# Optimization experiments

Hardware: AMD Instinct MI355X
Metric: run time of the kernel (lower is better)

## Reference

```python
"""Hybrid bidirectional encoder trunk, DEPTH layers.

Every layer (macaron):
  x = x + 1/2 * SwiGLU_1(RMSNorm(x))
  x = x + Mixer_l(RMSNorm(x))
  x = x + 1/2 * SwiGLU_2(RMSNorm(x))
Even layers: Mixer = W_out[ shortconv_A || GQA_B ] from one combined input projection.
  A: B * conv3( C * h ) (centred depthwise width-3 conv over positions).
  B: grouped-query attention, per-head RMS-normalised q/k, 2-D axial rotary
     (row = t // GRID_W, col = t % GRID_W), bidirectional, 128-query blocks.
Odd layers: Mixer = W_out[ pool_C || sgu_D ] from one combined input projection.
  C: four channel groups, centred window mean (radius 1,2,4,8) minus token,
     cumulative-sum form, per-group linear map, per-channel scale.
  D: gMLP spatial gating in 128-position chunks: u * (W_s norm(v) + b).
Final RMSNorm.
Input x: (BATCH, SEQ, D_MODEL) float32. Output: (BATCH, SEQ, D_MODEL).
"""
import jax, jax.numpy as jnp
from jax import lax


D_MODEL = 1024
BATCH = 16
SEQ = 2048
DEPTH = 4

GRID_W = 64
HEAD_DIM = 64
N_Q_HEADS = 8
N_KV_HEADS = 2
Q_PER_KV = N_Q_HEADS // N_KV_HEADS
ATTN_WIDTH = N_Q_HEADS * HEAD_DIM
KV_WIDTH = N_KV_HEADS * HEAD_DIM
ROPE_THETA = 10000.0
Q_BLOCK = 128
CONV_WIDTH = D_MODEL // 2
POOL_WINDOWS = (2, 4, 8, 16)
N_POOL_GROUPS = 4
POOL_WIDTH = D_MODEL // 2
POOL_GROUP = POOL_WIDTH // N_POOL_GROUPS
SGU_WIDTH = D_MODEL // 2
N_SGU_GROUPS = 4
SGU_GROUP = SGU_WIDTH // N_SGU_GROUPS
SGU_CHUNK = 128
D_FF = 2816
EPS = 1e-6
EVEN_IN = 3 * CONV_WIDTH + ATTN_WIDTH + 2 * KV_WIDTH
EVEN_SPLITS = (CONV_WIDTH, 2 * CONV_WIDTH, 3 * CONV_WIDTH,
               3 * CONV_WIDTH + ATTN_WIDTH, 3 * CONV_WIDTH + ATTN_WIDTH + KV_WIDTH)
EVEN_MIX = CONV_WIDTH + ATTN_WIDTH
ODD_IN = POOL_WIDTH + 2 * SGU_WIDTH
ODD_SPLITS = (POOL_WIDTH, POOL_WIDTH + SGU_WIDTH)
ODD_MIX = POOL_WIDTH + SGU_WIDTH


def rms_norm(x, g):
    xf = x.astype(jnp.float32)
    y = xf * lax.rsqrt(jnp.mean(xf * xf, axis=-1, keepdims=True) + EPS)
    return (y * g.astype(jnp.float32)).astype(x.dtype)


def swiglu(x, w_in, w_out):
    g, u = jnp.split(x @ w_in, 2, axis=-1)
    return (jax.nn.silu(g) * u) @ w_out


def axial_rope_tables(seq):
    rows = seq // GRID_W
    r_idx, c_idx = jnp.meshgrid(jnp.arange(rows), jnp.arange(GRID_W), indexing='ij')
    r_idx = r_idx.reshape(-1).astype(jnp.float32)
    c_idx = c_idx.reshape(-1).astype(jnp.float32)
    n_freq = HEAD_DIM // 4
    inv = ROPE_THETA ** (-jnp.arange(n_freq, dtype=jnp.float32) / n_freq)
    ang = jnp.concatenate([r_idx[:, None] * inv, c_idx[:, None] * inv], axis=-1)
    return jnp.cos(ang), jnp.sin(ang)


def apply_rope(x, cos, sin):
    b, s, h, d = x.shape
    xf = x.astype(jnp.float32).reshape(b, s, h, d // 2, 2)
    x0, x1 = xf[..., 0], xf[..., 1]
    c = cos[None, :, None, :]
    sn = sin[None, :, None, :]
    out = jnp.stack([x0 * c - x1 * sn, x0 * sn + x1 * c], axis=-1)
    return out.reshape(b, s, h, d).astype(x.dtype)


def blocked_gqa(q, k, v):
    b, s, _, _ = q.shape
    nblk = s // Q_BLOCK
    qb = q.reshape(b, nblk, Q_BLOCK, N_KV_HEADS, Q_PER_KV, HEAD_DIM).transpose(1, 0, 2, 3, 4, 5)
    scale = HEAD_DIM ** -0.5

    def one_block(qi):
        sc = jnp.einsum('bqkgd,bskd->bkgqs', qi, k).astype(jnp.float32) * scale
        p = jax.nn.softmax(sc, axis=-1).astype(v.dtype)
        return jnp.einsum('bkgqs,bskd->bqkgd', p, v)

    o = lax.map(one_block, qb)
    return o.transpose(1, 0, 2, 3, 4, 5).reshape(b, s, ATTN_WIDTH)


def short_conv(h, w):
    hp = jnp.pad(h, ((0, 0), (1, 1), (0, 0)))
    return hp[:, :-2] * w[0] + hp[:, 1:-1] * w[1] + hp[:, 2:] * w[2]


def even_mixer(h, w_in, conv_w, q_g, k_g, w_out, cos, sin):
    b, s, _ = h.shape
    gate_b, gate_c, hc, q, k, v = jnp.split(h @ w_in, list(EVEN_SPLITS), axis=-1)
    a_out = gate_b * short_conv(gate_c * hc, conv_w)
    q = apply_rope(rms_norm(q.reshape(b, s, N_Q_HEADS, HEAD_DIM), q_g), cos, sin)
    k = apply_rope(rms_norm(k.reshape(b, s, N_KV_HEADS, HEAD_DIM), k_g), cos, sin)
    v = v.reshape(b, s, N_KV_HEADS, HEAD_DIM)
    b_out = blocked_gqa(q, k, v)
    return jnp.concatenate([a_out, b_out], axis=-1) @ w_out


def multiscale_pool(p):
    b, s, _ = p.shape
    pf = p.astype(jnp.float32)
    cs = jnp.concatenate([jnp.zeros((b, 1, POOL_WIDTH), jnp.float32), jnp.cumsum(pf, axis=1)], axis=1)
    t = jnp.arange(s)
    outs = []
    for gi, w in enumerate(POOL_WINDOWS):
        r = w // 2
        lo = jnp.maximum(t - r, 0)
        hi = jnp.minimum(t + r, s - 1)
        sl = slice(gi * POOL_GROUP, (gi + 1) * POOL_GROUP)
        csg = cs[:, :, sl]
        win = csg[:, hi + 1] - csg[:, lo]
        cnt = (hi - lo + 1).astype(jnp.float32)[None, :, None]
        outs.append(win / cnt - pf[:, :, sl])
    return jnp.concatenate(outs, axis=-1).astype(p.dtype)


def chunked_sgu(u, v, norm_g, w_s, b_s):
    b, s, _ = u.shape
    v = rms_norm(v, norm_g)
    n = s // SGU_CHUNK
    vc = v.reshape(b, n, SGU_CHUNK, N_SGU_GROUPS, SGU_GROUP)
    mixed = jnp.einsum('gpq,bnqgc->bnpgc', w_s, vc) + b_s.T[None, None, :, :, None]
    return u * mixed.reshape(b, s, SGU_WIDTH)


def odd_mixer(h, w_in, pool_w, pool_scale, sgu_norm, sgu_w, sgu_b, w_out):
    b, s, _ = h.shape
    p, u, v = jnp.split(h @ w_in, list(ODD_SPLITS), axis=-1)
    pooled = multiscale_pool(p).reshape(b, s, N_POOL_GROUPS, POOL_GROUP)
    c_out = jnp.einsum('bsgc,gcd->bsgd', pooled, pool_w).reshape(b, s, POOL_WIDTH) * pool_scale
    d_out = chunked_sgu(jax.nn.gelu(u), jax.nn.gelu(v), sgu_norm, sgu_w, sgu_b)
    return jnp.concatenate([c_out, d_out], axis=-1) @ w_out


def setup_inputs(seed: int = 0) -> dict:
    key = jax.random.key(seed)
    ks = jax.random.split(key, 24)
    n_even = (DEPTH + 1) // 2
    n_odd = DEPTH // 2
    f32 = jnp.float32

    def nrm(k, shape, scale):
        return jax.random.normal(k, shape, f32) * scale

    def gain(k, shape):
        return 1.0 + 0.02 * jax.random.normal(k, shape, f32)

    return {
        'x': jax.random.normal(ks[0], (BATCH, SEQ, D_MODEL), f32),
        'ffn1_norm': gain(ks[1], (DEPTH, D_MODEL)),
        'ffn1_w_in': nrm(ks[2], (DEPTH, D_MODEL, 2 * D_FF), D_MODEL ** -0.5),
        'ffn1_w_out': nrm(ks[3], (DEPTH, D_FF, D_MODEL), D_FF ** -0.5),
        'mix_norm': gain(ks[4], (DEPTH, D_MODEL)),
        'ffn2_norm': gain(ks[5], (DEPTH, D_MODEL)),
        'ffn2_w_in': nrm(ks[6], (DEPTH, D_MODEL, 2 * D_FF), D_MODEL ** -0.5),
        'ffn2_w_out': nrm(ks[7], (DEPTH, D_FF, D_MODEL), D_FF ** -0.5),
        'ev_w_in': nrm(ks[8], (n_even, D_MODEL, EVEN_IN), D_MODEL ** -0.5),
        'ev_conv_w': nrm(ks[9], (n_even, 3, CONV_WIDTH), 3 ** -0.5),
        'ev_q_norm': gain(ks[10], (n_even, HEAD_DIM)),
        'ev_k_norm': gain(ks[11], (n_even, HEAD_DIM)),
        'ev_w_out': nrm(ks[12], (n_even, EVEN_MIX, D_MODEL), EVEN_MIX ** -0.5),
        'od_w_in': nrm(ks[13], (n_odd, D_MODEL, ODD_IN), D_MODEL ** -0.5),
        'od_pool_w': nrm(ks[14], (n_odd, N_POOL_GROUPS, POOL_GROUP, POOL_GROUP), POOL_GROUP ** -0.5),
        'od_pool_scale': 1.0 + 0.1 * jax.random.normal(ks[15], (n_odd, POOL_WIDTH), f32),
        'od_sgu_norm': gain(ks[16], (n_odd, SGU_WIDTH)),
        'od_sgu_w': nrm(ks[17], (n_odd, N_SGU_GROUPS, SGU_CHUNK, SGU_CHUNK), SGU_CHUNK ** -0.5),
        'od_sgu_b': 1.0 + 0.01 * jax.random.normal(ks[18], (n_odd, N_SGU_GROUPS, SGU_CHUNK), f32),
        'od_w_out': nrm(ks[19], (n_odd, ODD_MIX, D_MODEL), ODD_MIX ** -0.5),
        'final_norm': gain(ks[20], (D_MODEL,)),
    }


def reference(x, ffn1_norm, ffn1_w_in, ffn1_w_out, mix_norm, ffn2_norm, ffn2_w_in, ffn2_w_out,
              ev_w_in, ev_conv_w, ev_q_norm, ev_k_norm, ev_w_out,
              od_w_in, od_pool_w, od_pool_scale, od_sgu_norm, od_sgu_w, od_sgu_b, od_w_out,
              final_norm):
    s = x.shape[1]
    cos, sin = axial_rope_tables(s)
    for layer in range(DEPTH):
        x = x + 0.5 * swiglu(rms_norm(x, ffn1_norm[layer]), ffn1_w_in[layer], ffn1_w_out[layer])
        h = rms_norm(x, mix_norm[layer])
        j = layer // 2
        if layer % 2 == 0:
            x = x + even_mixer(h, ev_w_in[j], ev_conv_w[j], ev_q_norm[j], ev_k_norm[j], ev_w_out[j], cos, sin)
        else:
            x = x + odd_mixer(h, od_w_in[j], od_pool_w[j], od_pool_scale[j], od_sgu_norm[j],
                              od_sgu_w[j], od_sgu_b[j], od_w_out[j])
        x = x + 0.5 * swiglu(rms_norm(x, ffn2_norm[layer]), ffn2_w_in[layer], ffn2_w_out[layer])
    return rms_norm(x, final_norm)
```

## Files before the change

kernel.hip:

```cpp
#include <hip/hip_runtime.h>
#include <hip/hip_cooperative_groups.h>
#include <hip/hip_bf16.h>
#include <cstdio>
#include <cstdint>
#include <cmath>
namespace pg8 {
#define PG8_LAS __attribute__((address_space(3)))
typedef unsigned short bf16_t;
typedef short bf16x8 __attribute__((ext_vector_type(8)));
typedef float f32x4 __attribute__((ext_vector_type(4)));
typedef unsigned u32x4 __attribute__((ext_vector_type(4)));
constexpr int BM = 256, BK = 64, HALF = 128, HTB = HALF * BK * 2  , STAGE_BYTES = 8 * HTB, NXCD = 8, WGM = 8;

__host__ __device__ __forceinline__ int lds_byte(int r, int c) { const int st = (r >> 4) * 2 + (c >> 5), rr = r & 15, cc = c & 31, ob = rr * 64 + cc * 2; return st * 1024 + (ob ^ (((ob >> 9) & 1) << 5)); }
__host__ __device__ __forceinline__ void stage_rc(int b, int& R, int& C) { const int st = b / 1024, sb = b % 1024, swz = sb ^ (((sb >> 9) & 1) << 5); R = (st >> 1) * 16 + swz / 64; C = (st & 1) * 32 + (swz % 64) / 2; }
__host__ __device__ __forceinline__ int perm32(int rho) { const int n = rho >> 4, i = rho & 15; return 8 * (i >> 2) + 4 * n + (i & 3); }

struct Unit { int pm, pn; };
struct Gemm { const bf16_t* A; const bf16_t* Bt; int M, N, K; };

struct StaticOrder {
    int nM, nN, nwg, G, c;
    __host__ __device__ void init(int M, int N, int G_, int c_) { nM = M / BM; nN = N / BM; nwg = nM * nN; G = G_; c = c_; }
    __host__ __device__ bool next(int i, Unit& u) const {
        const long L = (long)i * G + c; if (L >= nwg) return false;
        int wgid = (int)L; { const int q = nwg / NXCD, r = nwg % NXCD, xcd = wgid % NXCD, off = wgid / NXCD; wgid = (xcd < r ? xcd * (q + 1) : r * (q + 1) + (xcd - r) * q) + off; }
        const int nig = WGM * nN, gid = wgid / nig, fm = gid * WGM, gsz = (nM - fm) < WGM ? (nM - fm) : WGM;
        u.pm = fm + ((wgid % nig) % gsz); u.pn = (wgid % nig) / gsz; return true;
    }
    __device__ __forceinline__ void a_ready(const Unit&) const {}
    __device__ __forceinline__ void done(const Unit&) const {}
};
__device__ __forceinline__ unsigned cvt_pk_bf16(float lo, float hi) { unsigned r; asm volatile("v_cvt_pk_bf16_f32 %0, %1, %2" : "=v"(r) : "v"(lo), "v"(hi)); return r; }
typedef float f32x2 __attribute__((ext_vector_type(2)));
__device__ __forceinline__ float row_rs(const float* ssq, int row) { const f32x4 p = *(const f32x4*)(ssq + 4 * (size_t)row); return __builtin_amdgcn_rsqf(((p[0] + p[1]) + (p[2] + p[3])) * (1.0f / 1024.0f) + 1e-6f); }
__device__ __forceinline__ float silu_f(float g) { return g * __builtin_amdgcn_rcpf(1.0f + __builtin_amdgcn_exp2f(-1.4426950408889634f * g)); }
struct EpiSwiGLU {
    static constexpr bool PERM = true, AFTER_DRAIN = false;
    bf16_t* O; int ldc; const float* ssq;
    __device__ __forceinline__ void operator()(const f32x4 (&acc)[2][2][4][2], const Unit& u, int wr, int wc, int fr, int fq) const {
        const int row0 = u.pm * BM + wr * 64 + fr, col0 = u.pn * HALF + wc * 32 + 8 * fq;
#pragma unroll
        for (int ai = 0; ai < 2; ++ai)
#pragma unroll
            for (int m = 0; m < 4; ++m) { const int row = row0 + ai * HALF + m * 16; const float rs = row_rs(ssq, row);
                const f32x4 g0 = acc[ai][0][m][0] * rs, g1 = acc[ai][0][m][1] * rs, u0 = acc[ai][1][m][0] * rs, u1 = acc[ai][1][m][1] * rs;
                u32x4 w; w.x = cvt_pk_bf16(silu_f(g0[0]) * u0[0], silu_f(g0[1]) * u0[1]); w.y = cvt_pk_bf16(silu_f(g0[2]) * u0[2], silu_f(g0[3]) * u0[3]);
                w.z = cvt_pk_bf16(silu_f(g1[0]) * u1[0], silu_f(g1[1]) * u1[1]); w.w = cvt_pk_bf16(silu_f(g1[2]) * u1[2], silu_f(g1[3]) * u1[3]);
                *(u32x4*)(O + (size_t)row * ldc + col0) = w; }
    }
};
struct EpiRowScale {
    static constexpr bool PERM = true, AFTER_DRAIN = false;
    bf16_t* O; int ldc; const float* ssq;
    __device__ __forceinline__ void operator()(const f32x4 (&acc)[2][2][4][2], const Unit& u, int wr, int wc, int fr, int fq) const {
        const int row0 = u.pm * BM + wr * 64 + fr, col0 = u.pn * BM + wc * 32 + 8 * fq;
#pragma unroll
        for (int ai = 0; ai < 2; ++ai)
#pragma unroll
            for (int m = 0; m < 4; ++m) { const int row = row0 + ai * HALF + m * 16; const float rs = row_rs(ssq, row); bf16_t* rowp = O + (size_t)row * ldc + col0;
#pragma unroll
                for (int bj = 0; bj < 2; ++bj) { const f32x4 v0 = acc[ai][bj][m][0] * rs, v1 = acc[ai][bj][m][1] * rs;
                    u32x4 w; w.x = cvt_pk_bf16(v0[0], v0[1]); w.y = cvt_pk_bf16(v0[2], v0[3]); w.z = cvt_pk_bf16(v1[0], v1[1]); w.w = cvt_pk_bf16(v1[2], v1[3]);
                    *(u32x4*)(rowp + bj * HALF) = w; } }
    }
};
struct EpiResid {
    static constexpr bool PERM = false, AFTER_DRAIN = false;
    const float* base; float* out; bf16_t* xb; float* ssq_out; float alpha;
    __device__ __forceinline__ void operator()(const f32x4 (&acc)[2][2][4][2], const Unit& u, int wr, int wc, int fr, int fq) const {
        typedef unsigned u32x2v __attribute__((ext_vector_type(2)));
        PG8_LAS float* P = (PG8_LAS float*)(STAGE_BYTES);
        const int row0 = u.pm * BM + wr * 64 + fr, col0 = u.pn * BM + wc * 32 + 4 * fq;
#pragma unroll
        for (int ai = 0; ai < 2; ++ai)
#pragma unroll
            for (int m = 0; m < 4; ++m) { const int row = row0 + ai * HALF + m * 16; const size_t off = (size_t)row * 1024 + col0; float s = 0.f;
#pragma unroll
                for (int bj = 0; bj < 2; ++bj)
#pragma unroll
                    for (int n = 0; n < 2; ++n) { const size_t o2 = off + bj * HALF + n * 16; const f32x4 b = *(const f32x4*)(base + o2); const f32x4 o = b + acc[ai][bj][m][n] * alpha;
                        *(f32x4*)(out + o2) = o; s += (o[0] * o[0] + o[1] * o[1]) + (o[2] * o[2] + o[3] * o[3]);
                        u32x2v w; w.x = cvt_pk_bf16(o[0], o[1]); w.y = cvt_pk_bf16(o[2], o[3]); *(u32x2v*)(xb + o2) = w; }
                s += __shfl_xor(s, 16); s += __shfl_xor(s, 32);
                if (fq == 0) P[(ai * HALF + wr * 64 + m * 16 + fr) * 4 + wc] = s;
                if (m & 1) asm volatile("" ::: "memory"); }
        asm volatile("s_waitcnt lgkmcnt(0)" ::: "memory"); __builtin_amdgcn_s_barrier(); asm volatile("" ::: "memory");
        int t = threadIdx.x; asm volatile("" : "+v"(t));
        if (t < 256) { const f32x4 p = *(const PG8_LAS f32x4*)(P + 4 * t); ssq_out[(size_t)(u.pm * BM + t) * 4 + u.pn] = (p[0] + p[1]) + (p[2] + p[3]); }
    }
};

template <class Epi, class Sched, bool ALIGN_EPI = false, bool SP2 = false>
__device__ __forceinline__ void gemm_phase(PG8_LAS unsigned char* lds, const Gemm g, const Sched& S, const Epi& E) {
    int tid_ = threadIdx.x; asm volatile("" : "+v"(tid_));
    const int tid = tid_, wid = __builtin_amdgcn_readfirstlane(tid >> 6), lane = tid & 63, wr = wid >> 2, wc = wid & 3, fr = lane & 15, fq = lane >> 4;
    const int K = g.K, nt = K / BK;
    unsigned voffA[2], voffB[2];
#pragma unroll
    for (int i = 0; i < 2; ++i) { int R, C; stage_rc(tid * 16 + i * 8192, R, C); const int Rb = Epi::PERM ? ((R & ~31) + perm32(R & 31)) : R;
        voffA[i] = (unsigned)(R * K + C) * 2u; voffB[i] = (unsigned)(Rb * K + C) * 2u; }
    const size_t kstep = (size_t)(BK * 2);
    const size_t hstep = (size_t)HALF * K * 2;
    const size_t tstep = 2 * hstep;
    const unsigned ldsw = (unsigned)wid * 1024u;
    const int aoff = lds_byte(wr * 64 + fr, fq * 8), boff = lds_byte(wc * 32 + fr, fq * 8);
#define PG8_SA(b, h) (((b) * 2 + (h)) * HTB)
#define PG8_SB(b, h) ((4 + (b) * 2 + (h)) * HTB)
#define PG8_STAGE(bufoff, gbase, voff) do { _Pragma("unroll") for (int _i = 0; _i < 2; ++_i) \
        __builtin_amdgcn_global_load_lds((const unsigned*)((const char*)(gbase) + (voff)[_i]), (PG8_LAS unsigned*)(lds + (bufoff) + ldsw + _i * 8192), 16, 0, 0); } while (0)
#define PG8_LDA(dst, b, h) do { _Pragma("unroll") for (int m = 0; m < 4; ++m) _Pragma("unroll") for (int k = 0; k < 2; ++k) dst[m][k] = *(const PG8_LAS bf16x8*)(lds + PG8_SA(b, h) + aoff + m * 2048 + k * 1024); } while (0)
#define PG8_LDB(dst, b, h) do { _Pragma("unroll") for (int n = 0; n < 2; ++n) _Pragma("unroll") for (int k = 0; k < 2; ++k) dst[n][k] = *(const PG8_LAS bf16x8*)(lds + PG8_SB(b, h) + boff + n * 2048 + k * 1024); } while (0)
#define PG8_MMA(ai, bj, At, Bt) do { __builtin_amdgcn_s_setprio(1); _Pragma("unroll") for (int m = 0; m < 4; ++m) _Pragma("unroll") for (int n = 0; n < 2; ++n) _Pragma("unroll") for (int k = 0; k < 2; ++k) \
        acc[ai][bj][m][n] = __builtin_amdgcn_mfma_f32_16x16x32_bf16(Bt[n][k], At[m][k], acc[ai][bj][m][n], 0, 0, 0); __builtin_amdgcn_s_setprio(0); } while (0)
#define PG8_WAIT_V(n) asm volatile("s_waitcnt vmcnt(" #n ")" ::: "memory")
#define PG8_WAIT_L(n) asm volatile("s_waitcnt lgkmcnt(" #n ")" ::: "memory")
#define PG8_BAR __builtin_amdgcn_s_barrier()
#define PG8_SCHED __builtin_amdgcn_sched_barrier(0)
    Unit cur, nxt; int ui = 0;
    if (!S.next(0, cur)) return;
    f32x4 acc[2][2][4][2];
#pragma unroll
    for (int a = 0; a < 2; ++a)
#pragma unroll
        for (int b = 0; b < 2; ++b)
#pragma unroll
            for (int m = 0; m < 4; ++m)
#pragma unroll
                for (int n = 0; n < 2; ++n) acc[a][b][m][n] = (f32x4){0.f, 0.f, 0.f, 0.f};
    bf16x8 At[4][2], B0[2][2], B1[2][2];
    const char* cA = (const char*)g.A + (size_t)cur.pm * tstep; const char* cB = (const char*)g.Bt + (size_t)cur.pn * tstep;
    S.a_ready(cur);
    if constexpr (SP2) {
        PG8_STAGE(PG8_SB(0, 0), cB, voffB); PG8_STAGE(PG8_SB(0, 1), cB + hstep, voffB); PG8_STAGE(PG8_SA(0, 0), cA, voffA); PG8_STAGE(PG8_SA(0, 1), cA + hstep, voffA);
        if (wr == 1) PG8_BAR;
        PG8_WAIT_V(2); PG8_BAR;
// ... 359 lines not shown

__device__ __forceinline__ XcdBarrier xcd_barrier_post(unsigned* bar, volatile LAS unsigned* st) {
    XcdBarrier b; b.bar = bar; b.x = xb_xcc_id(); b.st = st;
    if (threadIdx.x == 0) (void)xb_add(&bar[XB_XCNT(b.x)], 1u);
    return b;
}
__device__ __forceinline__ void xcd_barrier_complete(unsigned* bar, unsigned x, unsigned& nloc, unsigned& nx) {
    const unsigned G = gridDim.x * gridDim.y * gridDim.z;
    unsigned sum, cnt, mine, sp = 0u;
    for (;;) {
        sum = 0u; cnt = 0u; mine = 0u;
#pragma unroll
        for (unsigned j = 0; j < 16; ++j) { const unsigned c = xb_ld(&bar[XB_XCNT(j)]); sum += c; cnt += (c > 0u) ? 1u : 0u; mine = (j == x) ? c : mine; }
        if (sum == G) break;
        __builtin_amdgcn_s_sleep(1);
        if ((++sp & 255u) == 0u) { if (xb_ld(&bar[XB_TMO])) break; if (sp > XB_SPIN_CAP) { atomicAdd(&bar[XB_TMO], 1u); break; } }
    }
    nloc = mine > 0u ? mine : 1u; nx = cnt > 0u ? cnt : 1u;
}

__device__ __forceinline__ void xcd_barrier(const XcdBarrier& b) {
    asm volatile("s_waitcnt vmcnt(0)" ::: "memory");
    __syncthreads();
    if (threadIdx.x == 0) {
        unsigned* bar = b.bar;
        __builtin_amdgcn_s_waitcnt(0);
        unsigned nloc = b.st[0], nx = b.st[1];
        if (nloc == 0u) { xcd_barrier_complete(bar, b.x, nloc, nx); b.st[0] = nloc; b.st[1] = nx; }
        const unsigned old = xb_add(&bar[XB_XSUB(b.x)], 1u);
        const unsigned gen = old / nloc;
        if (old + 1u == (gen + 1u) * nloc) {
            __builtin_amdgcn_fence(__ATOMIC_RELEASE, "agent");
            asm volatile("s_waitcnt vmcnt(0)" ::: "memory");
            const unsigned og = xb_add(&bar[XB_TOP], 1u);
            const unsigned tg = og / nx;
            if (og + 1u == (tg + 1u) * nx) xb_add(&bar[XB_TOPGEN], 1u);
            else XB_SPIN(xb_ld(&bar[XB_TOPGEN]) == tg, bar);
            __builtin_amdgcn_fence(__ATOMIC_ACQUIRE, "agent");
            xb_add(&bar[XB_XGEN(b.x)], 1u);
            asm volatile("s_waitcnt vmcnt(0)" ::: "memory");
        } else {
            XB_SPIN(xb_ld(&bar[XB_XGEN(b.x)]) == gen, bar);
            __builtin_amdgcn_fence(__ATOMIC_ACQUIRE, "agent");
            asm volatile("s_waitcnt vmcnt(0)" ::: "memory");
        }
    }
    __syncthreads();
}


enum { I_X = 0, I_F1N, I_F1WI, I_F1WO, I_MIXN, I_F2N, I_F2WI, I_F2WO, I_EVWI, I_EVCONV, I_EVQN, I_EVKN, I_EVWO, I_ODWI, I_ODPW, I_ODPS, I_ODSN, I_ODSW, I_ODSB, I_ODWO, I_FINN };

__device__ __forceinline__ void tr_item(const float* W, int ldw, const float* gain, bf16* WT, int dstK, int koff, int k0, int n0, int drow, LAS float* scr, int lane) {
#pragma unroll 8
    for (int i = 0; i < 32; ++i) { const int kk = 2 * i + (lane >> 5); float w = W[(size_t)(k0 + kk) * ldw + n0 + (lane & 31)]; if (gain) w *= gain[k0 + kk]; scr[kk * 33 + (lane & 31)] = w; }
    LDS_WAIT(); asm volatile("" ::: "memory");
    const int c = lane & 7;
#pragma unroll
    for (int j = 0; j < 4; ++j) { const int n = (lane >> 3) + 8 * j; const LAS float* s = scr + (8 * c) * 33 + n;
        v4u o; o.x = pk2(s[0 * 33], s[1 * 33]); o.y = pk2(s[2 * 33], s[3 * 33]); o.z = pk2(s[4 * 33], s[5 * 33]); o.w = pk2(s[6 * 33], s[7 * 33]);
        *(GAS v4u*)(WT + (size_t)(drow + n) * dstK + koff + k0 + 8 * c) = o; }
    LDS_WAIT(); asm volatile("" ::: "memory");
}

__device__ __forceinline__ void p0_prologue(const Args& a, LAS unsigned char* lds, int gw, int NGW, int gtid, int GT, int wave, int lane) {
    unsigned char* ws = a.ws;
    LAS float* scr = (LAS float*)(lds + wave * 16384);
    constexpr int N_W1 = 8 * 2816, N_W2 = 8 * 1408, N_EI = 2 * 1152, N_EO = 2 * 512, N_OI = 2 * 768, N_OO = 2 * 256, NITEMS = N_W1 + N_W2 + N_EI + N_EO + N_OI + N_OO;
    for (int it = gw; it < NITEMS; it += NGW) {
        int r = it; const float* W; const float* gain = nullptr; bf16* WT; int ldw, dstK, koff = 0, nblk, mode = 0;
        if (r < N_W1) { const int m = r / 2816; r -= m * 2816; const int l = m & 3, f2 = m >> 2; W = a.in[f2 ? I_F2WI : I_F1WI] + (size_t)l * 1024 * 5632; gain = a.in[f2 ? I_F2N : I_F1N] + l * 1024;
            WT = (bf16*)(ws + WS_W1T) + (size_t)m * 5632 * 1024; ldw = 5632; dstK = 1024; nblk = 176; mode = 1; }
        else if ((r -= N_W1) < N_W2) { const int m = r / 1408; r -= m * 1408; const int l = m & 3, f2 = m >> 2; W = a.in[f2 ? I_F2WO : I_F1WO] + (size_t)l * 2816 * 1024;
            WT = (bf16*)(ws + WS_W2T) + (size_t)m * 1024 * 2816; ldw = 1024; dstK = 2816; nblk = 32; }
        else if ((r -= N_W2) < N_EI) { const int j = r / 1152; r -= j * 1152; W = a.in[I_EVWI] + (size_t)j * 1024 * 2304; gain = a.in[I_MIXN] + (2 * j) * 1024;
            WT = (bf16*)(ws + WS_EVIN) + (size_t)j * 2304 * 1024; ldw = 2304; dstK = 1024; nblk = 72; }
        else if ((r -= N_EI) < N_EO) { const int j = r / 512; r -= j * 512; W = a.in[I_EVWO] + (size_t)j * 1024 * 1024;
            WT = (bf16*)(ws + WS_EVOUT) + (size_t)j * 1024 * 1024; ldw = 1024; dstK = 1024; nblk = 32; }
        else if ((r -= N_EO) < N_OI) { const int j = r / 768; r -= j * 768; W = a.in[I_ODWI] + (size_t)j * 1024 * 1536; gain = a.in[I_MIXN] + (2 * j + 1) * 1024;
            WT = (bf16*)(ws + WS_ODIN) + (size_t)j * 1536 * 1024; ldw = 1536; dstK = 1024; nblk = 48; }
        else { r -= N_OI; const int j = r / 256; r -= j * 256; W = a.in[I_ODWO] + (size_t)j * 1024 * 1024 + (size_t)512 * 1024;
            WT = (bf16*)(ws + WS_ODOUT) + (size_t)j * 1024 * 1024; ldw = 1024; dstK = 1024; koff = 512; nblk = 32; }
        const int kb = r / nblk, nb = r - kb * nblk, k0 = 64 * kb, n0 = 32 * nb;
        int drow = n0;
        if (mode == 1) { const int nn = n0 < 2816 ? n0 : n0 - 2816; drow = (nn >> 7) * 256 + (nn & 127) + (n0 < 2816 ? 0 : 128); }
        tr_item(W, ldw, gain, WT, dstK, koff, k0, n0, drow, scr, lane);
    }
    for (int it = gw; it < 2048; it += NGW) {
        const int j = it >> 10, g = (it >> 8) & 3, cb = (it >> 4) & 15, n = (it & 15) * 64 + lane;
        const float* pw = a.in[I_ODPW] + ((size_t)(j * 4 + g) * 128 + cb * 8) * 128; const float* sc = a.in[I_ODPS] + j * 512 + g * 128; const float* wo = a.in[I_ODWO] + (size_t)j * 1024 * 1024 + (size_t)(g * 128) * 1024 + n;
        float acc[8];
#pragma unroll
        for (int e = 0; e < 8; ++e) acc[e] = 0.f;
        for (int d = 0; d < 128; ++d) { const float wv = wo[(size_t)d * 1024] * sc[d];
#pragma unroll
            for (int e = 0; e < 8; ++e) acc[e] += pw[e * 128 + d] * wv; }
        v4u o; o.x = pk2(acc[0], acc[1]); o.y = pk2(acc[2], acc[3]); o.z = pk2(acc[4], acc[5]); o.w = pk2(acc[6], acc[7]);
        *(v4u*)((bf16*)(ws + WS_ODOUT) + (size_t)j * 1024 * 1024 + (size_t)n * 1024 + g * 128 + cb * 8) = o;
    }
    { const float* x = a.in[I_X]; bf16* xb = (bf16*)(ws + WS_XB); float* ssq0 = (float*)(ws + WS_SSQ);
      for (int m = gw; m < M; m += NGW) { const f32x4* xr = (const f32x4*)(x + (size_t)m * 1024) + lane; f32x4 v[4]; float s = 0.f;
#pragma unroll
          for (int j = 0; j < 4; ++j) { v[j] = xr[64 * j]; s += (v[j].x * v[j].x + v[j].y * v[j].y) + (v[j].z * v[j].z + v[j].w * v[j].w); }
          s = wave_sum(s); if (lane == 0) *(f32x4*)(ssq0 + 4 * (size_t)m) = (f32x4){s, 0.f, 0.f, 0.f};
          v2u* o8 = (v2u*)(xb + (size_t)m * 1024) + lane;
#pragma unroll
          for (int j = 0; j < 4; ++j) { v2u w; w.x = pk2(v[j].x, v[j].y); w.y = pk2(v[j].z, v[j].w); o8[64 * j] = w; } } }
    { const f32x4* s = (const f32x4*)a.in[I_ODSW]; v2u* o = (v2u*)(ws + WS_SGUW); for (int i = gtid; i < 2 * 4 * 128 * 128 / 4; i += GT) { const f32x4 v = s[i]; v2u w; w.x = pk2(v.x, v.y); w.y = pk2(v.z, v.w); o[i] = w; } }
}

__device__ __forceinline__ void even_prep(bf16* proj, bf16* mix, const float* qg, const float* kg, const float* convw, int gtid, int GT) {
    for (int it = gtid; it < M * 80; it += GT) {
        const int tok = it / 80, r = it - tok * 80, h = r >> 3, sub = r & 7;
        bf16* p = proj + (size_t)tok * EV_IN + 1536 + h * 64 + sub * 8;
        const v4u w = *(const v4u*)p; float x[8]; UNPACK8(x, w);
        float s = 0.f;
#pragma unroll
        for (int e = 0; e < 8; ++e) s += x[e] * x[e];
        s += __shfl_xor(s, 1); s += __shfl_xor(s, 2); s += __shfl_xor(s, 4);
        const float rs = __builtin_amdgcn_rsqf(s * (1.0f / 64.0f) + EPS);
        const float* gn = (h < 8 ? qg : kg) + sub * 8;
        const f32x4 g0 = *(const f32x4*)gn, g1 = *(const f32x4*)(gn + 4);
        const float gv[8] = {g0.x, g0.y, g0.z, g0.w, g1.x, g1.y, g1.z, g1.w};
        const int t = tok & (SEQ - 1); const float pos = (float)(sub < 4 ? (t >> 6) : (t & 63));
        const float osc = h < 8 ? attn_body::C2 : 1.0f;
        float o[8];
#pragma unroll
        for (int e = 0; e < 4; ++e) { const int j = (sub & 3) * 4 + e; const float inv = __builtin_amdgcn_exp2f(-(float)j * 0.83048202372184059f);
            const float ang = pos * inv, c = __cosf(ang), sn = __sinf(ang);
            const float x0 = x[2 * e] * rs * gv[2 * e], x1 = x[2 * e + 1] * rs * gv[2 * e + 1];
            o[2 * e] = (x0 * c - x1 * sn) * osc; o[2 * e + 1] = (x0 * sn + x1 * c) * osc; }
        v4u ow; ow.x = pk2(o[0], o[1]); ow.y = pk2(o[2], o[3]); ow.z = pk2(o[4], o[5]); ow.w = pk2(o[6], o[7]);
        *(v4u*)p = ow;
    }
    for (int it = gtid; it < M * 64; it += GT) {
        const int tok = it >> 6, c = (it & 63) * 8, t = tok & (SEQ - 1);
        const bf16* pr = proj + (size_t)tok * EV_IN + c;
        const v4u zero = (v4u){0u, 0u, 0u, 0u};
        const v4u wb = *(const v4u*)pr, wc1 = *(const v4u*)(pr + 512), wh1 = *(const v4u*)(pr + 1024);
        const v4u wc0 = t > 0 ? *(const v4u*)(pr - EV_IN + 512) : zero, wh0 = t > 0 ? *(const v4u*)(pr - EV_IN + 1024) : zero;
        const v4u wc2 = t < SEQ - 1 ? *(const v4u*)(pr + EV_IN + 512) : zero, wh2 = t < SEQ - 1 ? *(const v4u*)(pr + EV_IN + 1024) : zero;
        float gb[8], c0[8], h0[8], c1[8], h1[8], c2[8], h2[8];
        UNPACK8(gb, wb); UNPACK8(c0, wc0); UNPACK8(h0, wh0); UNPACK8(c1, wc1); UNPACK8(h1, wh1); UNPACK8(c2, wc2); UNPACK8(h2, wh2);
        const f32x4 a0 = *(const f32x4*)(convw + c), a1 = *(const f32x4*)(convw + c + 4), b0 = *(const f32x4*)(convw + 512 + c), b1 = *(const f32x4*)(convw + 512 + c + 4), d0 = *(const f32x4*)(convw + 1024 + c), d1 = *(const f32x4*)(convw + 1024 + c + 4);
        const float w0[8] = {a0.x, a0.y, a0.z, a0.w, a1.x, a1.y, a1.z, a1.w}, w1[8] = {b0.x, b0.y, b0.z, b0.w, b1.x, b1.y, b1.z, b1.w}, w2[8] = {d0.x, d0.y, d0.z, d0.w, d1.x, d1.y, d1.z, d1.w};
        float o[8];
#pragma unroll
        for (int e = 0; e < 8; ++e) o[e] = gb[e] * (w0[e] * (c0[e] * h0[e]) + w1[e] * (c1[e] * h1[e]) + w2[e] * (c2[e] * h2[e]));
        v4u ow; ow.x = pk2(o[0], o[1]); ow.y = pk2(o[2], o[3]); ow.z = pk2(o[4], o[5]); ow.w = pk2(o[6], o[7]);
        *(v4u*)(mix + (size_t)tok * 1024 + c) = ow;
    }
}

__device__ __forceinline__ void odd_pool(const bf16* proj, bf16* mix, int gtid, int GT) {
    for (int it = gtid; it < M * 64; it += GT) {
        const int tok = it >> 6, c = (it & 63) * 8, t = tok & (SEQ - 1), r = 1 << (c >> 7);
        const int lo = t - r < 0 ? 0 : t - r, hi = t + r > SEQ - 1 ? SEQ - 1 : t + r;
        const bf16* pb = proj + (size_t)(tok - t) * OD_IN + c;
        float acc[8];
#pragma unroll
        for (int e = 0; e < 8; ++e) acc[e] = 0.f;
        for (int tt = lo; tt <= hi; ++tt) { const v4u w = *(const v4u*)(pb + (size_t)tt * OD_IN); float x[8]; UNPACK8(x, w);
#pragma unroll
            for (int e = 0; e < 8; ++e) acc[e] += x[e]; }
        const float inv = 1.0f / (float)(hi - lo + 1);
        const v4u ws_ = *(const v4u*)(pb + (size_t)t * OD_IN); float xs[8]; UNPACK8(xs, ws_);
        v4u ow; ow.x = pk2(acc[0] * inv - xs[0], acc[1] * inv - xs[1]); ow.y = pk2(acc[2] * inv - xs[2], acc[3] * inv - xs[3]);
        ow.z = pk2(acc[4] * inv - xs[4], acc[5] * inv - xs[5]); ow.w = pk2(acc[6] * inv - xs[6], acc[7] * inv - xs[7]);
        *(v4u*)(mix + (size_t)tok * 1024 + c) = ow;
    }
}

__device__ __forceinline__ void sgu_chunk(int ch, const bf16* proj, const bf16* sguw, const float* norm_g, const float* b_s, bf16* mix, LAS unsigned char* lds, int tid, int lane, int wave) {
    LAS float* rstd = (LAS float*)lds;
    LAS unsigned short* vnT = (LAS unsigned short*)(lds + 512);
    const size_t row0 = (size_t)ch * 128;
    const int q = tid >> 2, part = tid & 3, fr = lane & 15, fq = lane >> 4;
    { const bf16* vp = proj + (row0 + q) * OD_IN + 1024 + part * 128; float s = 0.f;
#pragma unroll 4
      for (int i = 0; i < 16; ++i) { const v4u w = *(const v4u*)(vp + 8 * i); float x[8]; UNPACK8(x, w);
#pragma unroll
          for (int e = 0; e < 8; ++e) { const float gl = gelu_tanh(x[e]); s += gl * gl; } }
      s += __shfl_xor(s, 1); s += __shfl_xor(s, 2);
      if (part == 0) rstd[q] = __builtin_amdgcn_rsqf(s * (1.0f / 512.0f) + EPS); }
    __syncthreads();
    for (int g = 0; g < 4; ++g) {
        { const float rs = rstd[q]; const int cs = part * 32; const bf16* vp = proj + (row0 + q) * OD_IN + 1024 + g * 128 + cs; const float* ng = norm_g + g * 128 + cs;
#pragma unroll
          for (int i = 0; i < 4; ++i) { const v4u w = *(const v4u*)(vp + 8 * i); float x[8]; UNPACK8(x, w);
              const f32x4 n0 = *(const f32x4*)(ng + 8 * i), n1 = *(const f32x4*)(ng + 8 * i + 4); const float nv[8] = {n0.x, n0.y, n0.z, n0.w, n1.x, n1.y, n1.z, n1.w};
#pragma unroll
              for (int e = 0; e < 8; ++e) vnT[(cs + 8 * i + e) * 136 + q] = (unsigned short)f2bf(gelu_tanh(x[e]) * rs * nv[e]); } }
        __syncthreads();
        f32x4 acc[8];
#pragma unroll
        for (int n = 0; n < 8; ++n) acc[n] = (f32x4){0.f, 0.f, 0.f, 0.f};
        const int p = 16 * wave + fr;
#pragma unroll
        for (int ks = 0; ks < 4; ++ks) { const bf16x8 af = *(const bf16x8*)(sguw + ((size_t)(g * 128 + p) * 128 + 32 * ks + 8 * fq));
#pragma unroll
            for (int n = 0; n < 8; ++n) { const bf16x8 bfv = *(const LAS bf16x8*)(vnT + (16 * n + fr) * 136 + 32 * ks + 8 * fq);
                acc[n] = __builtin_amdgcn_mfma_f32_16x16x32_bf16(bfv, af, acc[n], 0, 0, 0); } }
        const float bias = b_s[g * 128 + p];
        const bf16* up = proj + (row0 + p) * OD_IN + 512 + g * 128 + 4 * fq; bf16* op = mix + (row0 + p) * 1024 + 512 + g * 128 + 4 * fq;
#pragma unroll
        for (int n = 0; n < 8; ++n) { const v2u uw = *(const v2u*)(up + 16 * n);
            v2u ow; ow.x = pk2(gelu_tanh(bflo(uw.x)) * (acc[n][0] + bias), gelu_tanh(bfhi(uw.x)) * (acc[n][1] + bias)); ow.y = pk2(gelu_tanh(bflo(uw.y)) * (acc[n][2] + bias), gelu_tanh(bfhi(uw.y)) * (acc[n][3] + bias));
            *(v2u*)(op + 16 * n) = ow; }
        __syncthreads();
    }
}

struct Ctx { int tid, lane, wave, G, bx, vcu, gw, NGW, gtid, GT; };
__device__ __forceinline__ Ctx mkctx() {
    Ctx c; int t = threadIdx.x; asm volatile("" : "+v"(t)); int g = gridDim.x, b = blockIdx.x; asm volatile("" : "+s"(g), "+s"(b));
    c.tid = t; c.lane = t & 63; c.wave = __builtin_amdgcn_readfirstlane(t >> 6); c.G = g; c.bx = b;
    c.vcu = (g % 8 == 0) ? (b % 8) * (g / 8) + b / 8 : b;
    c.gw = c.vcu * NWAVES + c.wave; c.NGW = g * NWAVES; c.gtid = b * (NWAVES * 64) + t; c.GT = g * NWAVES * 64; return c;
}
__device__ __forceinline__ const Args* kargs() { auto p = __builtin_amdgcn_kernarg_segment_ptr(); asm volatile("" : "+s"(p)); return (const Args*)p; }
#define CG_SYNC() do { asm volatile("s_waitcnt vmcnt(0) lgkmcnt(0)" ::: "memory"); __syncthreads(); cg::this_grid().sync(); __builtin_amdgcn_fence(__ATOMIC_ACQUIRE, "agent"); asm volatile("s_waitcnt vmcnt(0)" ::: "memory"); } while (0)
#define GRID_SYNC() do { XcdBarrier b_; b_.bar = (unsigned*)(kargs()->ws + WS_BAR); b_.x = xb_xcc_id(); b_.st = (volatile LAS unsigned*)(lds + MISC_OFF); xcd_barrier(b_); } while (0)

__global__ void __launch_bounds__(NWAVES * 64, 2) mega_fwd(Args args_unused) {
    extern __shared__ __attribute__((aligned(16))) unsigned char lds_raw[];
    LAS unsigned char* lds = (LAS unsigned char*)lds_raw;
    if (threadIdx.x == 0) { ((volatile LAS unsigned*)(lds + MISC_OFF))[0] = 0u; ((volatile LAS unsigned*)(lds + MISC_OFF))[1] = 0u; }
    __syncthreads();
    (void)xcd_barrier_post((unsigned*)(kargs()->ws + WS_BAR), (volatile LAS unsigned*)(lds + MISC_OFF));
#ifndef DUP_P0
#define DUP_P0 0
#endif
    for (int rp = 0; rp <= DUP_P0; ++rp) { const Ctx c = mkctx(); const Args* A = kargs(); p0_prologue(*A, lds, c.gw, c.NGW, c.gtid, c.GT, c.wave, c.lane); }
    CG_SYNC();

    for (int j = 0; j < 12; ++j) {
        const int l = j / 3, kind = j - 3 * l;
        if (kind != 1) {
            const int wi = (kind == 2 ? 4 : 0) + l;
#ifndef DUP_G1
#define DUP_G1 0
#endif
            for (int rp = 0; rp <= DUP_G1; ++rp) { const Ctx c = mkctx(); const Args* A = kargs(); unsigned char* ws = A->ws;
              pg8::Gemm g{(const bf16*)(ws + WS_XB), (const bf16*)(ws + WS_W1T) + (size_t)wi * 5632 * 1024, M, 2 * DFF, DMODEL}; pg8::StaticOrder S; S.init(M, 2 * DFF, c.G, c.bx);
              pg8::EpiSwiGLU E{(bf16*)(ws + WS_ACT), DFF, (const float*)(ws + WS_SSQ) + (size_t)j * M * 4};
              pg8::gemm_phase<pg8::EpiSwiGLU, pg8::StaticOrder, true, true>(lds, g, S, E); }
            GRID_SYNC();
        } else {
            const int jj = l >> 1; const bool even = (l & 1) == 0;
#ifndef DUP_G3
#define DUP_G3 0
#endif
            for (int rp = 0; rp <= DUP_G3; ++rp) { const Ctx c = mkctx(); const Args* A = kargs(); unsigned char* ws = A->ws; const int N = even ? EV_IN : OD_IN;
              const bf16* wt = even ? (const bf16*)(ws + WS_EVIN) + (size_t)jj * EV_IN * 1024 : (const bf16*)(ws + WS_ODIN) + (size_t)jj * OD_IN * 1024;
              pg8::Gemm g{(const bf16*)(ws + WS_XB), wt, M, N, DMODEL}; pg8::StaticOrder S; S.init(M, N, c.G, c.bx);
              pg8::EpiRowScale E{(bf16*)(ws + WS_PROJ), N, (const float*)(ws + WS_SSQ) + (size_t)j * M * 4};
              pg8::gemm_phase<pg8::EpiRowScale, pg8::StaticOrder, true, true>(lds, g, S, E); }
            GRID_SYNC();
            if (even) {
                { const Ctx c = mkctx(); const Args* A = kargs(); unsigned char* ws = A->ws;
                  even_prep((bf16*)(ws + WS_PROJ), (bf16*)(ws + WS_MIX), A->in[I_EVQN] + jj * 64, A->in[I_EVKN] + jj * 64, A->in[I_EVCONV] + jj * 3 * 512, c.gtid, c.GT); }
                GRID_SYNC();
#ifndef DUP_ATTN
#define DUP_ATTN 0
#endif
                for (int rp = 0; rp <= DUP_ATTN; ++rp) { const Ctx c = mkctx(); const Args* A = kargs(); unsigned char* ws = A->ws; const attn_body::bf16* PROJ = (const attn_body::bf16*)(ws + WS_PROJ); attn_body::bf16* MIX = (attn_body::bf16*)(ws + WS_MIX);
                  for (int ui = c.vcu; ui < 1024; ui += c.G) {
                      const int bh = ui >> 3, qb = ui & 7, b = bh >> 3, h = bh & 7, kvh = h >> 2;
                      attn_body::attn_unit<8>(b, qb, PROJ + 1536 + h * 64, PROJ + 2048 + kvh * 64, PROJ + 2176 + kvh * 64, MIX + 512 + h * 64, (char*)lds_raw);
                  } }
            } else {
                { const Ctx c = mkctx(); const Args* A = kargs(); unsigned char* ws = A->ws; odd_pool((const bf16*)(ws + WS_PROJ), (bf16*)(ws + WS_MIX), c.gtid, c.GT); }
#ifndef DUP_SGU
#define DUP_SGU 0
#endif
                for (int rp = 0; rp <= DUP_SGU; ++rp)
                { const Ctx c = mkctx(); const Args* A = kargs(); unsigned char* ws = A->ws;
                  for (int ch = c.vcu; ch < 256; ch += c.G)
                      sgu_chunk(ch, (const bf16*)(ws + WS_PROJ), (const bf16*)(ws + WS_SGUW) + (size_t)jj * 4 * 128 * 128, A->in[I_ODSN] + jj * 512, A->in[I_ODSB] + jj * 512, (bf16*)(ws + WS_MIX), lds, c.tid, c.lane, c.wave); }
            }
            GRID_SYNC();
        }
#ifndef DUP_G2
#define DUP_G2 0
#endif
        for (int rp = 0; rp <= DUP_G2; ++rp) { const Ctx c = mkctx(); const Args* A = kargs(); unsigned char* ws = A->ws; float* out = A->out; const bool ffn = kind != 1; const int jj = l >> 1;
          const bf16* wt = ffn ? (const bf16*)(ws + WS_W2T) + (size_t)((kind == 2 ? 4 : 0) + l) * 1024 * 2816 : ((l & 1) == 0 ? (const bf16*)(ws + WS_EVOUT) : (const bf16*)(ws + WS_ODOUT)) + (size_t)jj * 1024 * 1024;
          pg8::Gemm g{ffn ? (const bf16*)(ws + WS_ACT) : (const bf16*)(ws + WS_MIX), wt, M, DMODEL, ffn ? DFF : DMODEL}; pg8::StaticOrder S; S.init(M, DMODEL, c.G, c.bx);
          pg8::EpiResid E{(j == 0) ? A->in[I_X] : out, out, (bf16*)(ws + WS_XB), (float*)(ws + WS_SSQ) + (size_t)(j + 1) * M * 4, rp < DUP_G2 ? 0.0f : (ffn ? 0.5f : 1.0f)};
          pg8::gemm_phase<pg8::EpiResid, pg8::StaticOrder, true, true>(lds, g, S, E); }
        GRID_SYNC();
#ifdef DUP_SYNC
        GRID_SYNC(); GRID_SYNC();
#endif
    }
    { const Ctx c = mkctx(); const Args* A = kargs(); float* out = A->out; const float* ssq = (const float*)(A->ws + WS_SSQ) + (size_t)12 * M * 4; const f32x4* gf = (const f32x4*)A->in[I_FINN];
      for (int m = c.gw; m < M; m += c.NGW) { const float rs = pg8::row_rs(ssq, m); f32x4* xr = (f32x4*)(out + (size_t)m * 1024) + c.lane;
#pragma unroll
          for (int q = 0; q < 4; ++q) xr[64 * q] = xr[64 * q] * rs * gf[c.lane + 64 * q]; } }
}

extern "C" void kernel_launch(void* const* d_in, const int* in_sizes, int n_in, void* d_out, int out_size, void* d_ws, size_t ws_size, hipStream_t stream) {
    static int grid = 0;
    if (grid == 0) {
        if (n_in != 21 || in_sizes[0] != M * DMODEL || out_size != M * DMODEL || ws_size < WS_END) { fprintf(stderr, "kernel_launch: unexpected shapes (n_in %d, in0 %d, out %d, ws %zu)\n", n_in, n_in > 0 ? in_sizes[0] : -1, out_size, ws_size); grid = -1; return; }
        int dev = 0, cus = 0, per_cu = 0;
        if (hipGetDevice(&dev) != hipSuccess || hipDeviceGetAttribute(&cus, hipDeviceAttributeMultiprocessorCount, dev) != hipSuccess) { grid = -1; return; }
        if (hipFuncSetAttribute((const void*)mega_fwd, hipFuncAttributeMaxDynamicSharedMemorySize, LDS_BYTES) != hipSuccess) { fprintf(stderr, "kernel_launch: hipFuncSetAttribute failed\n"); grid = -1; return; }
        if (hipOccupancyMaxActiveBlocksPerMultiprocessor(&per_cu, (const void*)mega_fwd, NWAVES * 64, LDS_BYTES) != hipSuccess || per_cu < 1) { fprintf(stderr, "kernel_launch: occupancy query says %d\n", per_cu); per_cu = 1; }
        (void)hipGetLastError();
        grid = cus * per_cu;
    }
    if (grid < 0) return;
    if (hipMemsetAsync((char*)d_ws + WS_BAR, 0, BAR_BYTES, stream) != hipSuccess) { fprintf(stderr, "kernel_launch: hipMemsetAsync failed\n"); return; }
    Args a{};
    for (int i = 0; i < 21; ++i) a.in[i] = (const float*)d_in[i];
    a.out = (float*)d_out; a.ws = (unsigned char*)d_ws;
    void* params[] = {&a};
    hipError_t e = hipLaunchCooperativeKernel((const void*)mega_fwd, dim3(grid), dim3(NWAVES * 64), params, LDS_BYTES, stream);
    if (e != hipSuccess) fprintf(stderr, "kernel_launch: cooperative launch failed: %s (grid %d)\n", hipGetErrorString(e), grid);
}
```

Before: 6.727 ms.

## Keep residual stream in bf16 only and restructure odd-layer window pooling

The residual GEMM epilogue no longer reads and writes the fp32 residual. It reads the bf16 copy, adds the scaled accumulator, and writes bf16 back in place using a permuted column layout. The final RMSNorm is rebuilt from that bf16 buffer. The windowed pool becomes one wave per token-group tile with compile-time radius templates, and two small loops get batched loads and a larger unroll. This removes a large amount of fp32 residual memory traffic per layer phase, at the cost of accumulating the residual in bf16, which loses precision across layers.

```diff
diff --git a/kernel.hip b/kernel.hip
--- a/kernel.hip
+++ b/kernel.hip
@@ -66,22 +66,23 @@
     }
 };
 struct EpiResid {
-    static constexpr bool PERM = false, AFTER_DRAIN = false;
-    const float* base; float* out; bf16_t* xb; float* ssq_out; float alpha;
+    static constexpr bool PERM = true, AFTER_DRAIN = false;
+    bf16_t* xb; float* ssq_out; float alpha;
     __device__ __forceinline__ void operator()(const f32x4 (&acc)[2][2][4][2], const Unit& u, int wr, int wc, int fr, int fq) const {
-        typedef unsigned u32x2v __attribute__((ext_vector_type(2)));
         PG8_LAS float* P = (PG8_LAS float*)(STAGE_BYTES);
-        const int row0 = u.pm * BM + wr * 64 + fr, col0 = u.pn * BM + wc * 32 + 4 * fq;
+        const int row0 = u.pm * BM + wr * 64 + fr, col0 = u.pn * BM + wc * 32 + 8 * fq;
 #pragma unroll
         for (int ai = 0; ai < 2; ++ai)
 #pragma unroll
-            for (int m = 0; m < 4; ++m) { const int row = row0 + ai * HALF + m * 16; const size_t off = (size_t)row * 1024 + col0; float s = 0.f;
-#pragma unroll
-                for (int bj = 0; bj < 2; ++bj)
-#pragma unroll
-                    for (int n = 0; n < 2; ++n) { const size_t o2 = off + bj * HALF + n * 16; const f32x4 b = *(const f32x4*)(base + o2); const f32x4 o = b + acc[ai][bj][m][n] * alpha;
-                        *(f32x4*)(out + o2) = o; s += (o[0] * o[0] + o[1] * o[1]) + (o[2] * o[2] + o[3] * o[3]);
-                        u32x2v w; w.x = cvt_pk_bf16(o[0], o[1]); w.y = cvt_pk_bf16(o[2], o[3]); *(u32x2v*)(xb + o2) = w; }
+            for (int m = 0; m < 4; ++m) { const int row = row0 + ai * HALF + m * 16; bf16_t* rowp = xb + (size_t)row * 1024 + col0; float s = 0.f;
+#pragma unroll
+                for (int bj = 0; bj < 2; ++bj) { const u32x4 b = *(const u32x4*)(rowp + bj * HALF);
+                    const f32x4 b0 = {__builtin_bit_cast(float, b.x << 16), __builtin_bit_cast(float, b.x & 0xffff0000u), __builtin_bit_cast(float, b.y << 16), __builtin_bit_cast(float, b.y & 0xffff0000u)};
+                    const f32x4 b1 = {__builtin_bit_cast(float, b.z << 16), __builtin_bit_cast(float, b.z & 0xffff0000u), __builtin_bit_cast(float, b.w << 16), __builtin_bit_cast(float, b.w & 0xffff0000u)};
+                    const f32x4 o0 = b0 + acc[ai][bj][m][0] * alpha, o1 = b1 + acc[ai][bj][m][1] * alpha;
+                    s += ((o0[0] * o0[0] + o0[1] * o0[1]) + (o0[2] * o0[2] + o0[3] * o0[3])) + ((o1[0] * o1[0] + o1[1] * o1[1]) + (o1[2] * o1[2] + o1[3] * o1[3]));
+                    u32x4 w; w.x = cvt_pk_bf16(o0[0], o0[1]); w.y = cvt_pk_bf16(o0[2], o0[3]); w.z = cvt_pk_bf16(o1[0], o1[1]); w.w = cvt_pk_bf16(o1[2], o1[3]);
+                    *(u32x4*)(rowp + bj * HALF) = w; }
                 s += __shfl_xor(s, 16); s += __shfl_xor(s, 32);
                 if (fq == 0) P[(ai * HALF + wr * 64 + m * 16 + fr) * 4 + wc] = s;
                 if (m & 1) asm volatile("" ::: "memory"); }
@@ -547,7 +548,7 @@
 enum { I_X = 0, I_F1N, I_F1WI, I_F1WO, I_MIXN, I_F2N, I_F2WI, I_F2WO, I_EVWI, I_EVCONV, I_EVQN, I_EVKN, I_EVWO, I_ODWI, I_ODPW, I_ODPS, I_ODSN, I_ODSW, I_ODSB, I_ODWO, I_FINN };
 
 __device__ __forceinline__ void tr_item(const float* W, int ldw, const float* gain, bf16* WT, int dstK, int koff, int k0, int n0, int drow, LAS float* scr, int lane) {
-#pragma unroll 8
+#pragma unroll 16
     for (int i = 0; i < 32; ++i) { const int kk = 2 * i + (lane >> 5); float w = W[(size_t)(k0 + kk) * ldw + n0 + (lane & 31)]; if (gain) w *= gain[k0 + kk]; scr[kk * 33 + (lane & 31)] = w; }
     LDS_WAIT(); asm volatile("" ::: "memory");
     const int c = lane & 7;
@@ -587,9 +588,13 @@
         float acc[8];
 #pragma unroll
         for (int e = 0; e < 8; ++e) acc[e] = 0.f;
-        for (int d = 0; d < 128; ++d) { const float wv = wo[(size_t)d * 1024] * sc[d];
-#pragma unroll
-            for (int e = 0; e < 8; ++e) acc[e] += pw[e * 128 + d] * wv; }
+        for (int d0 = 0; d0 < 128; d0 += 16) { float wv[16];
+#pragma unroll
+            for (int d = 0; d < 16; ++d) wv[d] = wo[(size_t)(d0 + d) * 1024];
+#pragma unroll
+            for (int d = 0; d < 16; ++d) { const float w = wv[d] * sc[d0 + d];
+#pragma unroll
+                for (int e = 0; e < 8; ++e) acc[e] += pw[e * 128 + d0 + d] * w; } }
         v4u o; o.x = pk2(acc[0], acc[1]); o.y = pk2(acc[2], acc[3]); o.z = pk2(acc[4], acc[5]); o.w = pk2(acc[6], acc[7]);
         *(v4u*)((bf16*)(ws + WS_ODOUT) + (size_t)j * 1024 * 1024 + (size_t)n * 1024 + g * 128 + cb * 8) = o;
     }
@@ -647,22 +652,29 @@
     }
 }
 
-__device__ __forceinline__ void odd_pool(const bf16* proj, bf16* mix, int gtid, int GT) {
-    for (int it = gtid; it < M * 64; it += GT) {
-        const int tok = it >> 6, c = (it & 63) * 8, t = tok & (SEQ - 1), r = 1 << (c >> 7);
-        const int lo = t - r < 0 ? 0 : t - r, hi = t + r > SEQ - 1 ? SEQ - 1 : t + r;
-        const bf16* pb = proj + (size_t)(tok - t) * OD_IN + c;
-        float acc[8];
-#pragma unroll
-        for (int e = 0; e < 8; ++e) acc[e] = 0.f;
-        for (int tt = lo; tt <= hi; ++tt) { const v4u w = *(const v4u*)(pb + (size_t)tt * OD_IN); float x[8]; UNPACK8(x, w);
-#pragma unroll
-            for (int e = 0; e < 8; ++e) acc[e] += x[e]; }
-        const float inv = 1.0f / (float)(hi - lo + 1);
-        const v4u ws_ = *(const v4u*)(pb + (size_t)t * OD_IN); float xs[8]; UNPACK8(xs, ws_);
-        v4u ow; ow.x = pk2(acc[0] * inv - xs[0], acc[1] * inv - xs[1]); ow.y = pk2(acc[2] * inv - xs[2], acc[3] * inv - xs[3]);
-        ow.z = pk2(acc[4] * inv - xs[4], acc[5] * inv - xs[5]); ow.w = pk2(acc[6] * inv - xs[6], acc[7] * inv - xs[7]);
-        *(v4u*)(mix + (size_t)tok * 1024 + c) = ow;
+template <int R> __device__ __forceinline__ void pool_item(const bf16* pb, bf16* mp, int t) {
+    v4u w[2 * R + 1];
+#pragma unroll
+    for (int d = 0; d <= 2 * R; ++d) { const int tt = t + d - R; w[d] = (tt >= 0 && tt < SEQ) ? *(const v4u*)(pb + (size_t)tt * OD_IN) : (v4u){0u, 0u, 0u, 0u}; }
+    float acc[8];
+#pragma unroll
+    for (int e = 0; e < 8; ++e) acc[e] = 0.f;
+#pragma unroll
+    for (int d = 0; d <= 2 * R; ++d) { float x[8]; UNPACK8(x, w[d]);
+#pragma unroll
+        for (int e = 0; e < 8; ++e) acc[e] += x[e]; }
+    const int lo = t - R < 0 ? 0 : t - R, hi = t + R > SEQ - 1 ? SEQ - 1 : t + R;
+    const float inv = 1.0f / (float)(hi - lo + 1);
+    float xs[8]; UNPACK8(xs, w[R]);
+    v4u ow; ow.x = pk2(acc[0] * inv - xs[0], acc[1] * inv - xs[1]); ow.y = pk2(acc[2] * inv - xs[2], acc[3] * inv - xs[3]);
+    ow.z = pk2(acc[4] * inv - xs[4], acc[5] * inv - xs[5]); ow.w = pk2(acc[6] * inv - xs[6], acc[7] * inv - xs[7]);
+    *(v4u*)mp = ow;
+}
+__device__ __forceinline__ void odd_pool(const bf16* proj, bf16* mix, int gw, int NGW, int lane) {
+    for (int wi = gw; wi < M; wi += NGW) {
+        const int g = wi & 3, tok = (wi >> 2) * 4 + (lane >> 4), c = g * 128 + (lane & 15) * 8, t = tok & (SEQ - 1);
+        const bf16* pb = proj + (size_t)(tok - t) * OD_IN + c; bf16* mp = mix + (size_t)tok * 1024 + c;
+        if (g == 0) pool_item<1>(pb, mp, t); else if (g == 1) pool_item<2>(pb, mp, t); else if (g == 2) pool_item<4>(pb, mp, t); else pool_item<8>(pb, mp, t);
     }
 }
 
@@ -765,7 +777,7 @@
                       attn_body::attn_unit<8>(b, qb, PROJ + 1536 + h * 64, PROJ + 2048 + kvh * 64, PROJ + 2176 + kvh * 64, MIX + 512 + h * 64, (char*)lds_raw);
                   } }
             } else {
-                { const Ctx c = mkctx(); const Args* A = kargs(); unsigned char* ws = A->ws; odd_pool((const bf16*)(ws + WS_PROJ), (bf16*)(ws + WS_MIX), c.gtid, c.GT); }
+                { const Ctx c = mkctx(); const Args* A = kargs(); unsigned char* ws = A->ws; odd_pool((const bf16*)(ws + WS_PROJ), (bf16*)(ws + WS_MIX), c.gw, c.NGW, c.lane); }
 #ifndef DUP_SGU
 #define DUP_SGU 0
 #endif
@@ -779,20 +791,20 @@
 #ifndef DUP_G2
 #define DUP_G2 0
 #endif
-        for (int rp = 0; rp <= DUP_G2; ++rp) { const Ctx c = mkctx(); const Args* A = kargs(); unsigned char* ws = A->ws; float* out = A->out; const bool ffn = kind != 1; const int jj = l >> 1;
+        for (int rp = 0; rp <= DUP_G2; ++rp) { const Ctx c = mkctx(); const Args* A = kargs(); unsigned char* ws = A->ws; const bool ffn = kind != 1; const int jj = l >> 1;
           const bf16* wt = ffn ? (const bf16*)(ws + WS_W2T) + (size_t)((kind == 2 ? 4 : 0) + l) * 1024 * 2816 : ((l & 1) == 0 ? (const bf16*)(ws + WS_EVOUT) : (const bf16*)(ws + WS_ODOUT)) + (size_t)jj * 1024 * 1024;
           pg8::Gemm g{ffn ? (const bf16*)(ws + WS_ACT) : (const bf16*)(ws + WS_MIX), wt, M, DMODEL, ffn ? DFF : DMODEL}; pg8::StaticOrder S; S.init(M, DMODEL, c.G, c.bx);
-          pg8::EpiResid E{(j == 0) ? A->in[I_X] : out, out, (bf16*)(ws + WS_XB), (float*)(ws + WS_SSQ) + (size_t)(j + 1) * M * 4, rp < DUP_G2 ? 0.0f : (ffn ? 0.5f : 1.0f)};
+          pg8::EpiResid E{(bf16*)(ws + WS_XB), (float*)(ws + WS_SSQ) + (size_t)(j + 1) * M * 4, rp < DUP_G2 ? 0.0f : (ffn ? 0.5f : 1.0f)};
           pg8::gemm_phase<pg8::EpiResid, pg8::StaticOrder, true, true>(lds, g, S, E); }
         GRID_SYNC();
 #ifdef DUP_SYNC
         GRID_SYNC(); GRID_SYNC();
 #endif
     }
-    { const Ctx c = mkctx(); const Args* A = kargs(); float* out = A->out; const float* ssq = (const float*)(A->ws + WS_SSQ) + (size_t)12 * M * 4; const f32x4* gf = (const f32x4*)A->in[I_FINN];
-      for (int m = c.gw; m < M; m += c.NGW) { const float rs = pg8::row_rs(ssq, m); f32x4* xr = (f32x4*)(out + (size_t)m * 1024) + c.lane;
-#pragma unroll
-          for (int q = 0; q < 4; ++q) xr[64 * q] = xr[64 * q] * rs * gf[c.lane + 64 * q]; } }
+    { const Ctx c = mkctx(); const Args* A = kargs(); float* out = A->out; const bf16* xb = (const bf16*)(A->ws + WS_XB); const float* ssq = (const float*)(A->ws + WS_SSQ) + (size_t)12 * M * 4; const f32x4* gf = (const f32x4*)A->in[I_FINN];
+      for (int m = c.gw; m < M; m += c.NGW) { const float rs = pg8::row_rs(ssq, m); const v2u* xr = (const v2u*)(xb + (size_t)m * 1024) + c.lane; f32x4* orow = (f32x4*)(out + (size_t)m * 1024) + c.lane;
+#pragma unroll
+          for (int q = 0; q < 4; ++q) { const v2u w = xr[64 * q]; const f32x4 v = {bflo(w.x), bfhi(w.x), bflo(w.y), bfhi(w.y)}; orow[64 * q] = v * rs * gf[c.lane + 64 * q]; } } }
 }
 
 extern "C" void kernel_launch(void* const* d_in, const int* in_sizes, int n_in, void* d_out, int out_size, void* d_ws, size_t ws_size, hipStream_t stream) {
```

After: 6.010 ms. 1.12x faster.
